# Kernel tuning notes

Hardware: AMD Instinct MI355X
Metric: run time of the kernel (lower is better)

The kernel has to match this reference:

```python
import jax, jax.numpy as jnp
from jax import lax
import numpy as np

D_MODEL = 1024
BATCH = 8
SEQ = 2048
DEPTH = 2
DEC_BATCH = 128
DEC_SEQ = 8
PAST_LEN = 16384

N_EVEN = (DEPTH + 1) // 2
N_ODD = DEPTH // 2
MIX_HALF = D_MODEL // 2
A_WIDTH = MIX_HALF
CONV_W = 3
B_KDIM = 128
B_VDIM = 128
B_HEADS = MIX_HALF // B_VDIM
C_KDIM = 128
C_VDIM = 128
C_HEADS = MIX_HALF // C_VDIM
D_HDIM = 64
D_HEADS = MIX_HALF // D_HDIM
D_WIDTH = D_HEADS * D_HDIM
D_W_RANK = 64
D_A_RANK = 64
D_G_RANK = 128
D_FF = ((8 * D_MODEL // 3 + 127) // 128) * 128
N_MEM = 256
X_HEADS = 4
X_HDIM = D_MODEL // X_HEADS

CHUNK = 64
NORM_EPS = 1e-6
RWKV_GN_EPS = 64e-5
ROPE_BASE = 10000.0

EVEN_SIZES = (A_WIDTH, A_WIDTH, A_WIDTH, B_HEADS * B_KDIM, B_HEADS * B_KDIM, B_HEADS * B_VDIM, B_HEADS * B_VDIM)
C_SIZES = (C_HEADS * C_KDIM, C_HEADS * C_KDIM, C_HEADS * C_VDIM, C_HEADS * C_VDIM)
D_SIZES = (D_WIDTH, D_WIDTH, D_WIDTH, D_W_RANK, D_A_RANK, D_G_RANK)
EVEN_IN = sum(EVEN_SIZES)
C_IN = sum(C_SIZES)
D_IN = sum(D_SIZES)
ODD_IN = C_IN + D_IN
EVEN_OUT = A_WIDTH + B_HEADS * B_VDIM
ODD_OUT = C_HEADS * C_VDIM + D_WIDTH


def _split(t, sizes):
    idx = np.cumsum(np.array(sizes))[:-1].tolist()
    return jnp.split(t, idx, axis=-1)


def _heads(t, n):
    return t.reshape(t.shape[:-1] + (n, t.shape[-1] // n))


def _merge(t):
    return t.reshape(t.shape[:-2] + (t.shape[-2] * t.shape[-1],))


def rmsnorm(x, g):
    xf = x.astype(jnp.float32)
    y = xf * lax.rsqrt(jnp.mean(xf * xf, axis=-1, keepdims=True) + NORM_EPS)
    return (y * g.astype(jnp.float32)).astype(x.dtype)


def _head_rmsnorm(o, g):
    o = o * lax.rsqrt(jnp.mean(o * o, axis=-1, keepdims=True) + NORM_EPS)
    return _merge(o) * g.astype(jnp.float32)


def swiglu(x, w_gu, w_down):
    gate, up = jnp.split(x @ w_gu, 2, axis=-1)
    return (jax.nn.silu(gate) * up) @ w_down


def _rope(t, pos):
    half = t.shape[-1] // 2
    inv = ROPE_BASE ** (-jnp.arange(half, dtype=jnp.float32) / half)
    ang = pos.astype(jnp.float32)[:, None] * inv[None, :]
    cos = jnp.cos(ang)[None, :, None, :]
    sin = jnp.sin(ang)[None, :, None, :]
    t1, t2 = t[..., :half], t[..., half:]
    return jnp.concatenate([t1 * cos - t2 * sin, t1 * sin + t2 * cos], axis=-1)


def _chunk_len(T):
    return CHUNK if T % CHUNK == 0 else T


def _to_chunks(t, C):
    Bn, T, H, d = t.shape
    return t.reshape(Bn, T // C, C, H, d).transpose(1, 0, 3, 2, 4)


def _from_chunks(o):
    n, Bn, H, C, d = o.shape
    return o.transpose(1, 0, 3, 2, 4).reshape(Bn, n * C, H, d)


def gla_chunked(q, k, v, logf, S0):
    C = _chunk_len(q.shape[1])
    mask = jnp.tril(jnp.ones((C, C), dtype=bool))[:, :, None]

    def step(S, inp):
        qc, kc, vc, gc = inp
        b = jnp.cumsum(gc, axis=2)
        inter = jnp.einsum('bhck,bhkv->bhcv', qc * jnp.exp(b), S)
        diff = b[:, :, :, None, :] - b[:, :, None, :, :]
        dec = jnp.exp(jnp.where(mask, diff, -jnp.inf))
        att = jnp.einsum('bhik,bhjk,bhijk->bhij', qc, kc, dec)
        intra = jnp.einsum('bhij,bhjv->bhiv', att, vc)
        b_last = b[:, :, -1:, :]
        S = jnp.exp(b_last[:, :, 0, :])[..., None] * S + jnp.einsum(
            'bhck,bhcv->bhkv', kc * jnp.exp(b_last - b), vc)
        return S, inter + intra

    S, o = lax.scan(step, S0, (_to_chunks(q, C), _to_chunks(k, C), _to_chunks(v, C), _to_chunks(logf, C)))
    return _from_chunks(o), S


def retention_chunked(q, k, v, S0):
    C = _chunk_len(q.shape[1])
    lg = jnp.log1p(-jnp.exp2(-5.0 - jnp.arange(C_HEADS, dtype=jnp.float32)))[:, None]
    idx = jnp.arange(C, dtype=jnp.float32)
    q_dec = jnp.exp(lg * (idx + 1.0))[None, :, :, None]
    k_dec = jnp.exp(lg * (C - 1.0 - idx))[None, :, :, None]
    rel = idx[:, None] - idx[None, :]
    dmask = jnp.where(rel >= 0, jnp.exp(lg[:, :, None] * jnp.maximum(rel, 0.0)), 0.0)
    chunk_dec = jnp.exp(lg * C)[None, :, :, None]

    def step(S, inp):
        qc, kc, vc = inp
        inter = jnp.einsum('bhck,bhkv->bhcv', qc, S) * q_dec
        att = jnp.einsum('bhik,bhjk->bhij', qc, kc) * dmask
        intra = jnp.einsum('bhij,bhjv->bhiv', att, vc)
        S = chunk_dec * S + jnp.einsum('bhck,bhcv->bhkv', kc * k_dec, vc)
        return S, inter + intra

    S, o = lax.scan(step, S0, (_to_chunks(q, C), _to_chunks(k, C), _to_chunks(v, C)))
    return _from_chunks(o), S


def rwkv7_scan(r, w, k, v, a_vec, b_vec, S0):
    def step(S, inp):
        rt, wt, kt, vt, at, bt = inp
        sa = jnp.einsum('bhvk,bhk->bhv', S, at)
        S = S * wt[:, :, None, :] + sa[..., None] * bt[:, :, None, :] + vt[..., None] * kt[:, :, None, :]
        return S, jnp.einsum('bhvk,bhk->bhv', S, rt)

    xs = tuple(t.transpose(1, 0, 2, 3) for t in (r, w, k, v, a_vec, b_vec))
    S, o = lax.scan(step, S0, xs)
    return o.transpose(1, 0, 2, 3), S


def even_mixer(h, conv_buf, s_hgrn, w_in, w_out, conv_w, lb, gnorm):
    f32 = jnp.float32
    p = (h @ w_in).astype(f32)
    v_a, b_a, c_a, q_b, f_b, i_b, g_b = _split(p, EVEN_SIZES)
    u = c_a * v_a
    T = u.shape[1]
    ext = jnp.concatenate([conv_buf.astype(f32), u], axis=1)
    cw = conv_w.astype(f32)
    conv = sum(ext[:, j:j + T] * cw[j] for j in range(CONV_W))
    y_a = b_a * conv
    new_buf = ext[:, T:]
    lbf = lb.astype(f32)
    f = lbf + (1.0 - lbf) * jax.nn.sigmoid(f_b)
    q = _heads(jax.nn.silu(q_b), B_HEADS)
    k = _heads(1.0 - f, B_HEADS)
    logf = _heads(jnp.log(f), B_HEADS)
    v = _heads(i_b, B_HEADS)
    o, s_new = gla_chunked(q, k, v, logf, s_hgrn.astype(f32))
    y_b = _head_rmsnorm(o, gnorm) * jax.nn.silu(g_b)
    y = jnp.concatenate([y_a, y_b], axis=-1).astype(h.dtype) @ w_out
    return y, new_buf, s_new


def odd_mixer(h, pos, s_ret, s_rwkv, shift_prev, w_in, w_out, ret_gnorm, mu, w0, w2, a0, a2, g2,
              k_k, k_a, r_k, lnx_g, lnx_b):
    f32 = jnp.float32
    p = (h @ w_in).astype(f32)
    pc, pd = p[..., :C_IN], p[..., C_IN:]
    q, k, v, g = _split(pc, C_SIZES)
    q = _rope(_heads(q, C_HEADS), pos)
    k = _rope(_heads(k, C_HEADS), pos) * (C_KDIM ** -0.5)
    o_c, s_ret_new = retention_chunked(q, k, _heads(v, C_HEADS), s_ret.astype(f32))
    y_c = _head_rmsnorm(o_c, ret_gnorm) * jax.nn.silu(g)
    prev = jnp.concatenate([shift_prev.astype(f32)[:, None], pd[:, :-1]], axis=1)
    pm = pd + mu.astype(f32) * (prev - pd)
    r, kd, vd, w_dn, a_dn, g_dn = _split(pm, D_SIZES)
    w_log = -jax.nn.softplus(-(w0.astype(f32) + jnp.tanh(w_dn) @ w2.astype(f32))) - 0.5
    decay = jnp.exp(-jnp.exp(w_log))
    a = jax.nn.sigmoid(a0.astype(f32) + a_dn @ a2.astype(f32))
    gate = jax.nn.sigmoid(g_dn) @ g2.astype(f32)
    kk = _heads(kd * k_k.astype(f32), D_HEADS)
    kk = kk / jnp.maximum(jnp.linalg.norm(kk, axis=-1, keepdims=True), 1e-12)
    kd = kd * (1.0 + (a - 1.0) * k_a.astype(f32))
    r_h, k_h, v_h, a_h = (_heads(t, D_HEADS) for t in (r, kd, vd, a))
    o_d, s_rwkv_new = rwkv7_scan(r_h, _heads(decay, D_HEADS), k_h, v_h, -kk, kk * a_h, s_rwkv.astype(f32))
    mean = jnp.mean(o_d, axis=-1, keepdims=True)
    var = jnp.mean(jnp.square(o_d - mean), axis=-1, keepdims=True)
    on = _merge((o_d - mean) * lax.rsqrt(var + RWKV_GN_EPS)) * lnx_g.astype(f32) + lnx_b.astype(f32)
    bonus = _merge(jnp.sum(r_h * k_h * r_k.astype(f32), axis=-1, keepdims=True) * v_h)
    y_d = (on + bonus) * gate
    y = jnp.concatenate([y_c, y_d], axis=-1).astype(h.dtype) @ w_out
    return y, s_ret_new, s_rwkv_new, pd[:, -1]


def mem_kv(mem, mem_g, w_kv):
    k, v = jnp.split(rmsnorm(mem, mem_g) @ w_kv, 2, axis=-1)
    return _heads(k, X_HEADS), _heads(v, X_HEADS)


def cross_attend(h, mk, mv, wq, wo):
    q = _heads(h @ wq, X_HEADS)
    s = jnp.einsum('bthd,bmhd->bhtm', q, mk.astype(q.dtype)).astype(jnp.float32) * (X_HDIM ** -0.5)
    pr = jax.nn.softmax(s, axis=-1).astype(h.dtype)
    o = jnp.einsum('bhtm,bmhd->bthd', pr, mv.astype(h.dtype))
    return _merge(o) @ wo


def trunk(x, pos0, conv_buf, s_hgrn, s_ret, s_rwkv, s_shift, mem_k, mem_v, prm):
    T = x.shape[1]
    pos = pos0 + jnp.arange(T, dtype=jnp.int32)
    lb_all = jnp.cumsum(jax.nn.softmax(prm['hgrn_lb'].astype(jnp.float32), axis=0), axis=0)
    n_conv, n_hgrn, n_ret, n_rwkv, n_shift = [], [], [], [], []
    for l in range(DEPTH):
        x = x + 0.5 * swiglu(rmsnorm(x, prm['ffn1_norm'][l]), prm['ffn1_w_gu'][l], prm['ffn1_w_down'][l])
        h = rmsnorm(x, prm['mix_norm'][l])
        j = l // 2
        if l % 2 == 0:
            y, cb, sh = even_mixer(h, conv_buf[j], s_hgrn[j], prm['even_w_in'][j], prm['even_w_out'][j],
                                   prm['conv_w'][j], lb_all[j], prm['hgrn_gnorm'][j])
            n_conv.append(cb.astype(x.dtype))
            n_hgrn.append(sh.astype(x.dtype))
        else:
            y, sr, sw, ss = odd_mixer(h, pos, s_ret[j], s_rwkv[j], s_shift[j], prm['odd_w_in'][j],
                                      prm['odd_w_out'][j], prm['ret_gnorm'][j], prm['rwkv_mu'][j],
                                      prm['rwkv_w0'][j], prm['rwkv_w2'][j], prm['rwkv_a0'][j],
                                      prm['rwkv_a2'][j], prm['rwkv_g2'][j], prm['rwkv_k_k'][j],
                                      prm['rwkv_k_a'][j], prm['rwkv_r_k'][j], prm['rwkv_lnx_g'][j],
                                      prm['rwkv_lnx_b'][j])
            n_ret.append(sr.astype(x.dtype))
# ... rest of the reference not shown
```

## Files before the change

kernel.hip:

```cpp
#include <hip/hip_runtime.h>
#include <hip/hip_cooperative_groups.h>
#include <cstdio>
#include <cstdint>
namespace pg8 {
#define PG8_LAS __attribute__((address_space(3)))
typedef unsigned short bf16_t;
typedef short bf16x8 __attribute__((ext_vector_type(8)));
typedef float f32x4 __attribute__((ext_vector_type(4)));
typedef unsigned u32x4 __attribute__((ext_vector_type(4)));
constexpr int BM = 256, BK = 64, HALF = 128, HTB = HALF * BK * 2  , STAGE_BYTES = 8 * HTB, NXCD = 8, WGM = 8;

__host__ __device__ __forceinline__ int lds_byte(int r, int c) { const int st = (r >> 4) * 2 + (c >> 5), rr = r & 15, cc = c & 31, ob = rr * 64 + cc * 2; return st * 1024 + (ob ^ (((ob >> 9) & 1) << 5)); }
__host__ __device__ __forceinline__ void stage_rc(int b, int& R, int& C) { const int st = b / 1024, sb = b % 1024, swz = sb ^ (((sb >> 9) & 1) << 5); R = (st >> 1) * 16 + swz / 64; C = (st & 1) * 32 + (swz % 64) / 2; }
__host__ __device__ __forceinline__ int perm32(int rho) { const int n = rho >> 4, i = rho & 15; return 8 * (i >> 2) + 4 * n + (i & 3); }

struct Unit { int pm, pn, ks; };
struct Gemm { const bf16_t* A; const bf16_t* Bt; int M, N, K, ld; };

struct StaticOrder {
    int nM, nN, nwg, G, c, S;
    __host__ __device__ void init(int M, int N, int G_, int c_, int S_ = 1) { nM = M / BM; nN = N / BM; nwg = nM * nN; G = G_; c = c_; S = S_; }
    __host__ __device__ bool next(int i, Unit& u) const {
        const long L = (long)i * G + c;
        if (S > 1) { if (L >= (long)nwg * S) return false; const int r = (int)(L % nwg); u.ks = (int)(L / nwg); u.pm = r / nN; u.pn = r % nN; return true; }
// ... 7 lines not shown
    __device__ __forceinline__ void done(const Unit&) const {}
};

__device__ __forceinline__ unsigned cvt_pk_bf16(float lo, float hi) { unsigned r; asm volatile("v_cvt_pk_bf16_f32 %0, %1, %2" : "=v"(r) : "v"(lo), "v"(hi)); return r; }
typedef unsigned u32x2 __attribute__((ext_vector_type(2)));
__device__ __forceinline__ float fsigmoid(float x) { return __builtin_amdgcn_rcpf(1.f + __builtin_amdgcn_exp2f(-1.4426950408889634f * x)); }
__device__ __forceinline__ float fsilu(float x) { return x * fsigmoid(x); }
typedef unsigned long long ssq_t;
__device__ __forceinline__ ssq_t ssq_fix(float s) { return (ssq_t)(s * 16777216.0f); }
__device__ __forceinline__ float ssq_val(ssq_t v) { return (float)(unsigned)(v >> 32) * 256.0f + (float)(unsigned)v * (1.0f / 16777216.0f); }
enum EpiMode { EM_SWIGLU = 0, EM_SCALE = 1, EM_RESID = 2, EM_MEMKV = 3, EM_PARTIAL = 4 };
struct EpiAny {
    static constexpr bool AFTER_DRAIN = false;
    static constexpr int RED_OFF = 139264 + 1024 + 8192;
    int mode;
    __device__ __forceinline__ bool perm() const { return mode <= EM_SCALE; }
    void* p0; const float* p1; const float* p2; void* p3; int ldc; float scale;
    __device__ __forceinline__ void operator()(const f32x4 (&acc)[2][2][4][2], const Unit& u, int wr, int wc, int fr_, int fq_) const {
        int fr = fr_, fq = fq_; asm volatile("" : "+v"(fr), "+v"(fq));
        bf16_t* const O = (bf16_t*)p0; const ssq_t* const ssq = (const ssq_t*)p1;
        bf16_t* const xb = (bf16_t*)p0; ssq_t* const ssq_out = (ssq_t*)p3;
        float* const outk = (float*)p0; float* const outv = outk + 4194304; bf16_t* const kb = (bf16_t*)p3; bf16_t* const vt = kb + 4194304;
        const int rl0 = wr * 64 + fr;
        if (mode == EM_SWIGLU) {
            typedef float f32x2e __attribute__((ext_vector_type(2)));
            const int col0 = u.pn * HALF + wc * 32 + 8 * fq;
            float rsv[8];
#pragma unroll
            for (int q = 0; q < 8; ++q) rsv[q] = ssq_val(ssq[u.pm * BM + rl0 + (q >> 2) * HALF + (q & 3) * 16]);
#pragma unroll
            for (int ai = 0; ai < 2; ++ai)
// ... 23 lines not shown
            for (int q = 0; q < 8; ++q) rsv[q] = ssq ? ssq_val(ssq[u.pm * BM + rl0 + (q >> 2) * HALF + (q & 3) * 16]) : 0.f;
#pragma unroll
            for (int ai = 0; ai < 2; ++ai)
#pragma unroll
                for (int m = 0; m < 4; ++m) {
                    const int row = u.pm * BM + rl0 + ai * HALF + m * 16;
                    const float rs = ssq ? __builtin_amdgcn_rsqf(rsv[ai * 4 + m] * (1.0f / 1024.0f) + 1e-6f) : 1.0f;
#pragma unroll
                    for (int bj = 0; bj < 2; ++bj) {
                        const f32x4 v0 = acc[ai][bj][m][0] * rs, v1 = acc[ai][bj][m][1] * rs;
                        u32x4 w; w.x = cvt_pk_bf16(v0[0], v0[1]); w.y = cvt_pk_bf16(v0[2], v0[3]); w.z = cvt_pk_bf16(v1[0], v1[1]); w.w = cvt_pk_bf16(v1[2], v1[3]);
                        *(u32x4*)(O + (size_t)row * ldc + col0 + bj * HALF) = w;
                    }
                }
        } else if (mode == EM_RESID) {
            const int col0 = u.pn * BM + wc * 32 + 4 * fq;
            bf16_t* const xrow = xb + (size_t)(u.pm * BM) * 1024;
#pragma unroll
            for (int ai = 0; ai < 2; ++ai) {
                u32x2 xr[4][2][2];
#pragma unroll
                for (int m = 0; m < 4; ++m)
#pragma unroll
                    for (int bj = 0; bj < 2; ++bj)
#pragma unroll
                        for (int n = 0; n < 2; ++n) xr[m][bj][n] = *(const u32x2*)(xrow + (size_t)(rl0 + ai * HALF + m * 16) * 1024 + col0 + bj * HALF + n * 16);
#pragma unroll
                for (int m = 0; m < 4; ++m) {
                    const int rl = rl0 + ai * HALF + m * 16; const int row = u.pm * BM + rl;
                    float s = 0.f;
#pragma unroll
                    for (int bj = 0; bj < 2; ++bj)
#pragma unroll
                        for (int n = 0; n < 2; ++n) {
                            const int c = col0 + bj * HALF + n * 16;
                            const u32x2 q = xr[m][bj][n];
                            const f32x4 xi = {__uint_as_float(q.x << 16), __uint_as_float(q.x & 0xffff0000u), __uint_as_float(q.y << 16), __uint_as_float(q.y & 0xffff0000u)};
                            const f32x4 v = xi + acc[ai][bj][m][n] * scale;
                            s += (v[0] * v[0] + v[1] * v[1]) + (v[2] * v[2] + v[3] * v[3]);
                            u32x2 w; w.x = cvt_pk_bf16(v[0], v[1]); w.y = cvt_pk_bf16(v[2], v[3]);
                            *(u32x2*)(xrow + (size_t)rl * 1024 + c) = w;
                        }
                    s += __shfl_xor(s, 16); s += __shfl_xor(s, 32);
                    if (fq == 0) __hip_atomic_fetch_add(ssq_out + row, ssq_fix(s), __ATOMIC_RELAXED, __HIP_MEMORY_SCOPE_AGENT);
                }
            }
        } else if (mode == EM_PARTIAL) {
            bf16_t* slab = (bf16_t*)p0 + ((size_t)((u.pm * 4 + u.pn) * ldc + u.ks) * 8 + (wr * 4 + wc)) * (32 * 64 * 4) + (fq * 16 + fr) * 4;
            float one = 1.0f; asm volatile("" : "+v"(one));
#pragma unroll
            for (int ai = 0; ai < 2; ++ai)
#pragma unroll
                for (int bj = 0; bj < 2; ++bj)
#pragma unroll
                    for (int m = 0; m < 4; ++m)
#pragma unroll
                        for (int n = 0; n < 2; ++n) { const f32x4 v = acc[ai][bj][m][n] * one; u32x2 w; w.x = cvt_pk_bf16(v[0], v[1]); w.y = cvt_pk_bf16(v[2], v[3]);
                            *(u32x2*)(slab + (((ai * 2 + bj) * 4 + m) * 2 + n) * 256) = w; }
        } else {
            const int col0 = u.pn * BM + wc * 32 + 4 * fq;
            float rsv[8];
#pragma unroll
            for (int q = 0; q < 8; ++q) rsv[q] = ssq_val(ssq[u.pm * BM + rl0 + (q >> 2) * HALF + (q & 3) * 16]);
            const bool isv = ((u.pn * BM) & 2047) >= 1024;
            PG8_LAS bf16_t* const patch = (PG8_LAS bf16_t*)(size_t)(RED_OFF + (wr * 4 + wc) * 640);
#pragma unroll
            for (int ai = 0; ai < 2; ++ai)
#pragma unroll
                for (int m = 0; m < 4; ++m) {
                    const int row = u.pm * BM + rl0 + ai * HALF + m * 16;
                    const float rs = __builtin_amdgcn_rsqf(rsv[ai * 4 + m] * (1.0f / 1024.0f) + 1e-6f);
#pragma unroll
                    for (int bj = 0; bj < 2; ++bj)
#pragma unroll
                        for (int n = 0; n < 2; ++n) {
                            const int cg = col0 + bj * HALF + n * 16; const int l = cg >> 11, c = cg & 1023;
                            const f32x4 v = acc[ai][bj][m][n] * rs;
                            float* dst = (isv ? outv : outk) + ((size_t)l * 2048 + row) * 1024 + c;
                            *(f32x4*)dst = v;
                            const unsigned q0 = cvt_pk_bf16(v[0], v[1]), q1 = cvt_pk_bf16(v[2], v[3]);
                            if (!isv) { u32x2 w; w.x = q0; w.y = q1; *(u32x2*)(kb + ((size_t)l * 2048 + row) * 1024 + c) = w; }
                            else {
                                PG8_LAS bf16_t* pw = patch + (4 * fq) * 20 + fr;
                                pw[0] = (bf16_t)(q0 & 0xffffu); pw[20] = (bf16_t)(q0 >> 16); pw[40] = (bf16_t)(q1 & 0xffffu); pw[60] = (bf16_t)(q1 >> 16);
                                asm volatile("s_waitcnt lgkmcnt(0)" ::: "memory");
                                const u32x2 tv = *(const PG8_LAS u32x2*)(patch + fr * 20 + 4 * fq);
                                asm volatile("s_waitcnt lgkmcnt(0)" ::: "memory");
                                const int R0 = u.pm * BM + wr * 64 + ai * HALF + m * 16, C0 = (u.pn * BM + wc * 32 + bj * HALF + n * 16) & 1023;
                                const int rr = R0 + 4 * fq, b = rr >> 8, mm = rr & 255, cc = C0 + fr, h = cc >> 8, d = cc & 255;
                                *(u32x2*)(vt + ((((size_t)l * 8 + b) * 4 + h) * 256 + d) * 256 + mm) = tv;
                            }
                        }
                }
        }
    }
    template <class... T> __device__ __forceinline__ void fused(T&&...) const {}
};

template <class Epi, class Sched, bool ALIGN_EPI = false, bool SP2 = false>
__device__ __forceinline__ void gemm_phase(PG8_LAS unsigned char* lds, const Gemm g, const Sched& S, const Epi& E, int wave0) {
    int tid_l = wave0 * 64 + (int)__builtin_amdgcn_mbcnt_hi(~0u, __builtin_amdgcn_mbcnt_lo(~0u, 0u)); asm volatile("" : "+v"(tid_l));
    const int tid = tid_l, wid = __builtin_amdgcn_readfirstlane(tid >> 6), lane = tid & 63, wr = wid >> 2, wc = wid & 3, fr = lane & 15, fq = lane >> 4;
    const int K = g.K, LD = g.ld, nt = K / BK;
    unsigned voffA[2], voffB[2];
#pragma unroll
    for (int i = 0; i < 2; ++i) { int R, C; stage_rc(tid * 16 + i * 8192, R, C); const int Rb = E.perm() ? ((R & ~31) + perm32(R & 31)) : R;
        voffA[i] = (unsigned)(R * LD + C) * 2u; voffB[i] = (unsigned)(Rb * LD + C) * 2u; }
// ... 158 lines not shown
constexpr size_t WS_AP = WS_LB + al((size_t)MT * 1536 * 2);
constexpr size_t WS_MEMB = WS_AP + al((size_t)MT * 256 * 2);
constexpr size_t WS_KB = WS_MEMB + al((size_t)2048 * D * 2);
constexpr size_t WS_VT = WS_KB + al((size_t)2 * 2048 * D * 2);
constexpr size_t WS_RREC = WS_VT + al((size_t)2 * 2048 * D * 2);
constexpr size_t WS_RGB = WS_RREC + al((size_t)9216 * 18432);
constexpr size_t WS_SLAB = WS_RGB + al((size_t)9216 * 16 * 64 * 4);
constexpr size_t WS_END = WS_SLAB + al((size_t)16 * 11 * 262144);
static_assert(WS_VT - WS_KB == 4194304 * 2 && O_MVP - O_MKP == 4194304, "epilogue layout assumptions");
constexpr int CW_BAR = 4096;

constexpr int MAIN_BYTES = 139264;
constexpr int LDSCTL_OFF = MAIN_BYTES, MISC_OFF = LDSCTL_OFF + 320;
constexpr int PRM_OFF = MAIN_BYTES + 1024;
constexpr int LDS_BYTES = 160 * 1024;
static_assert(LDS_BYTES <= 160 * 1024 && pg8::EpiAny::RED_OFF == PRM_OFF + 8192 && pg8::EpiAny::RED_OFF + 8 * 640 <= LDS_BYTES, "LDS");

#define RLX_AGENT __ATOMIC_RELAXED, __HIP_MEMORY_SCOPE_AGENT
__device__ __forceinline__ int lane_id_v() { int x; asm volatile("v_mbcnt_lo_u32_b32 %0, -1, 0\n\tv_mbcnt_hi_u32_b32 %0, -1, %0" : "=v"(x)); return x; }
__device__ __forceinline__ float bf2f(bf16 u) { return __uint_as_float((unsigned)u << 16); }
__device__ __forceinline__ void unpack8(const u32x4v w, float (&f)[8]) {
    f[0] = __uint_as_float(w.x << 16); f[1] = __uint_as_float(w.x & 0xffff0000u); f[2] = __uint_as_float(w.y << 16); f[3] = __uint_as_float(w.y & 0xffff0000u);
    f[4] = __uint_as_float(w.z << 16); f[5] = __uint_as_float(w.z & 0xffff0000u); f[6] = __uint_as_float(w.w << 16); f[7] = __uint_as_float(w.w & 0xffff0000u);
}
__device__ __forceinline__ unsigned f2bf(float f) { unsigned u = __builtin_bit_cast(unsigned, f); return (u + 0x7fffu + ((u >> 16) & 1u)) >> 16; }
__device__ __forceinline__ unsigned pk2(float lo, float hi) { return f2bf(lo) | (f2bf(hi) << 16); }
template <int CTRL> __device__ __forceinline__ float dpp_f(float x) { return __builtin_bit_cast(float, __builtin_amdgcn_update_dpp(0, __builtin_bit_cast(int, x), CTRL, 0xF, 0xF, true)); }
__device__ __forceinline__ float wave_sum(float v) {
    v += dpp_f<0xB1>(v); v += dpp_f<0x4E>(v); v += dpp_f<0x141>(v); v += dpp_f<0x140>(v);
    const int iv = __builtin_bit_cast(int, v);
    return (__builtin_bit_cast(float, __builtin_amdgcn_readlane(iv, 0)) + __builtin_bit_cast(float, __builtin_amdgcn_readlane(iv, 16))) +
// ... 934 lines not shown
    const int lane = tid & 63, wave = __builtin_amdgcn_readfirstlane(tid >> 6), r32 = lane & 31, hh = lane >> 5;
    const int cu0 = (b * 8 + h) * 128, hc = h * 64 + lane;
    LAS unsigned char* recb = lds;
    LAS float* obuf = (LAS float*)(lds + 7 * REC_BYTES);
    const RwkvPar pr = rwkv_params(a, hc);
    f32x16 Sacc[2];
#pragma unroll
    for (int kt = 0; kt < 2; ++kt)
#pragma unroll
        for (int r = 0; r < 16; ++r) Sacc[kt][r] = 0.f;
    for (int i = tid; i < 6 * REC_BYTES / 16; i += NTHR) *(LAS u32x4v*)(recb + i * 16) = *(const u32x4v*)(RREC + (size_t)cu0 * REC_BYTES + i * 16);
    LAS unsigned* gbuf = (LAS unsigned*)(lds + PRM_OFF);
    for (int i = tid; i < 3 * 4096 / 16; i += NTHR) *(LAS u32x4v*)((LAS unsigned char*)gbuf + i * 16) = *(const u32x4v*)((const unsigned char*)RGB + (size_t)cu0 * 4096 + i * 16);
    __syncthreads();
    if (wave < 2) {
        R2Frags F0, F1;
        rwkv_r2_load(F0, recb, wave, r32, hh);
#define R2_SCAN(c, FC, FN) do { \
            f32x16 O_; rwkv_r2_issue(FC, recb + ((c) % 7) * REC_BYTES, hh, Sacc, O_); \
            asm volatile("" ::: "memory");        \
            if ((c) + 1 < 128) rwkv_r2_load(FN, recb + (((c) + 1) % 7) * REC_BYTES, wave, r32, hh);         \
            rwkv_r2_store(O_, obuf + ((c) & 1) * 1024, wave, r32, hh); \
            R2_BAR(); \
        } while (0)
#pragma unroll 1
        for (int c = 0; c < 128; c += 2) { R2_SCAN(c, F0, F1); R2_SCAN(c + 1, F1, F0); }
#undef R2_SCAN
    } else if (wave < 6) {
        R2_BAR();
#pragma unroll 1
        for (int c = 1; c < 128; ++c) {
            if (DO_POST) {
                const LAS float* ob = obuf + ((c & 1) ^ 1) * 1024; const LAS unsigned* gb = gbuf + ((c - 1) % 5) * 1024;
                float o[4]; unsigned gw[4]; float part[8];
#pragma unroll
                for (int tt = 0; tt < 4; ++tt) { const int tl = (wave - 2) * 4 + tt; o[tt] = ob[tl * 64 + lane]; gw[tt] = gb[tl * 64 + lane]; part[2 * tt] = o[tt]; part[2 * tt + 1] = o[tt] * o[tt]; }
                const int red = __builtin_bit_cast(int, reduce8(part, lane));
#pragma unroll
                for (int tt = 0; tt < 4; ++tt) {
                    const int tl = (wave - 2) * 4 + tt;
                    const int i1 = 2 * tt, i2 = 2 * tt + 1;
                    const float s1 = __builtin_bit_cast(float, __builtin_amdgcn_readlane(red, ((i1 & 4) ? 32 : 0) + ((i1 & 2) ? 16 : 0) + ((i1 & 1) ? 8 : 0)));
// ... 69 lines not shown
    const int lane = tid & 63, w = tid >> 6, ai = w >> 2, m = w & 3, fr = lane & 15, fq = lane >> 4;
    for (int task = bxl; task < 128; task += Gl) {
        const int tile = task >> 3, wid = task & 7, pm = tile >> 2, pn = tile & 3, wr = wid >> 2, wc = wid & 3;
        f32x4 v[2][2];
#pragma unroll
        for (int bj = 0; bj < 2; ++bj)
#pragma unroll
            for (int n = 0; n < 2; ++n) v[bj][n] = (f32x4){0.f, 0.f, 0.f, 0.f};
        u32x2v ld[S][2][2];
#pragma unroll
        for (int ks = 0; ks < S; ++ks) {
            const bf16* sp = slab + ((size_t)(tile * S + ks) * 8 + wid) * (32 * 64 * 4) + lane * 4;
#pragma unroll
            for (int bj = 0; bj < 2; ++bj)
#pragma unroll
                for (int n = 0; n < 2; ++n) ld[ks][bj][n] = *(const u32x2v*)(sp + (((ai * 2 + bj) * 4 + m) * 2 + n) * 256);
        }
#pragma unroll
        for (int ks = 0; ks < S; ++ks)
#pragma unroll
            for (int bj = 0; bj < 2; ++bj)
#pragma unroll
                for (int n = 0; n < 2; ++n) { const u32x2v q = ld[ks][bj][n];
                    v[bj][n] += (f32x4){__uint_as_float(q.x << 16), __uint_as_float(q.x & 0xffff0000u), __uint_as_float(q.y << 16), __uint_as_float(q.y & 0xffff0000u)}; }
        const int rl = pm * 256 + ai * 128 + wr * 64 + m * 16 + fr, row = MP + rl;
        const int col0 = pn * 256 + wc * 32 + 4 * fq;
        if (mode == pg8::EM_RESID) {
            float s = 0.f; u32x2v xiv[2][2];
#pragma unroll
            for (int bj = 0; bj < 2; ++bj)
#pragma unroll
// ... 81 lines not shown
    for (int mt = 0; mt < 8; ++mt) {
#pragma unroll
        for (int r = 0; r < 16; ++r) { const float p = __builtin_amdgcn_exp2f((S[mt][r] - mx) * c2); S[mt][r] = p; lsum += p; }
#pragma unroll
        for (int sp = 0; sp < 2; ++sp) {
            u32x4v pw; pw.x = pg8::cvt_pk_bf16(S[mt][8 * sp + 0], S[mt][8 * sp + 1]); pw.y = pg8::cvt_pk_bf16(S[mt][8 * sp + 2], S[mt][8 * sp + 3]);
            pw.z = pg8::cvt_pk_bf16(S[mt][8 * sp + 4], S[mt][8 * sp + 5]); pw.w = pg8::cvt_pk_bf16(S[mt][8 * sp + 6], S[mt][8 * sp + 7]);
            pf[mt][sp] = __builtin_bit_cast(bf16x8, pw);
        }
    }
    lsum += __shfl_xor(lsum, 32);
    const float il = 1.0f / lsum;
    attn_stage_tile<8>(VTp + (((size_t)l * 8 + b) * 4 + h) * 65536, 256, lds, tid);
    __syncthreads();
    const LAS unsigned char* vl = lds + r32 * 528 + 8 * hh;
    bf16* op = O + (size_t)(row0 + r32) * D + h * 256 + 4 * hh;
#pragma unroll 1
    for (int dg = 0; dg < 2; ++dg) {
        f32x16 acc[4];
#pragma unroll
        for (int q = 0; q < 4; ++q)
#pragma unroll
            for (int r = 0; r < 16; ++r) acc[q][r] = 0.f;
        const LAS unsigned char* vb = vl + dg * 4 * 32 * 528;
#pragma unroll
        for (int mt = 0; mt < 8; ++mt) {
#pragma unroll
            for (int sp = 0; sp < 2; ++sp) {
                const int m0 = mt * 32 + 16 * sp;
#pragma unroll
                for (int q = 0; q < 4; ++q) {
                    const LAS unsigned char* vq = vb + q * 32 * 528 + m0 * 2;
                    const s16x4 lo = *(const LAS s16x4*)vq, hi = *(const LAS s16x4*)(vq + 16);
                    const bf16x8 vf = (bf16x8){lo[0], lo[1], lo[2], lo[3], hi[0], hi[1], hi[2], hi[3]};
                    acc[q] = __builtin_amdgcn_mfma_f32_32x32x16_bf16(vf, pf[mt][sp], acc[q], 0, 0, 0);
                }
            }
            asm volatile("" ::: "memory");
        }
#pragma unroll
        for (int q = 0; q < 4; ++q)
#pragma unroll
            for (int g = 0; g < 4; ++g) {
                u32x2v wv; wv.x = pg8::cvt_pk_bf16(acc[q][4 * g] * il, acc[q][4 * g + 1] * il); wv.y = pg8::cvt_pk_bf16(acc[q][4 * g + 2] * il, acc[q][4 * g + 3] * il);
                *(u32x2v*)(op + (dg * 4 + q) * 32 + 8 * g) = wv;
            }
    }
    __syncthreads();
}
__device__ __forceinline__ void attn_sample_unit(int l, int b, int h, const bf16* Q, const float* CK, const float* CV, bf16* O, LAS unsigned char* lds, int tid) {
    const int lane = tid & 63, w = tid >> 6;
    LAS float* red = (LAS float*)lds;
    LAS float* ml = red + 16384;
    float qv[8][4];
#pragma unroll
    for (int t = 0; t < 8; ++t) { const u32x2v qq = *(const u32x2v*)(Q + (size_t)(MP + b * 8 + t) * D + h * 256 + 4 * lane);
        qv[t][0] = __uint_as_float(qq.x << 16); qv[t][1] = __uint_as_float(qq.x & 0xffff0000u); qv[t][2] = __uint_as_float(qq.y << 16); qv[t][3] = __uint_as_float(qq.y & 0xffff0000u); }
    const size_t base = (((size_t)l * 128 + b) * 256 + w * 32) * D + h * 256 + 4 * lane;
    const float* kbase = CK + base; const float* vbase = CV + base;
    float sc[32];
    f32x4 vr[16];
#pragma unroll
    for (int bt = 0; bt < 4; ++bt) {
        f32x4 kr[8];
#pragma unroll
        for (int i = 0; i < 8; ++i) kr[i] = *(const f32x4*)(kbase + (size_t)(bt * 8 + i) * D);
        if (bt < 2) {
#pragma unroll
            for (int i = 0; i < 8; ++i) vr[bt * 8 + i] = *(const f32x4*)(vbase + (size_t)(bt * 8 + i) * D);
        }
#pragma unroll
        for (int i = 0; i < 8; ++i) {
            float part[8];
#pragma unroll
            for (int t = 0; t < 8; ++t) part[t] = (qv[t][0] * kr[i].x + qv[t][1] * kr[i].y) + (qv[t][2] * kr[i].z + qv[t][3] * kr[i].w);
            sc[bt * 8 + i] = reduce8(part, lane) * 0.0625f;
        }
    }
    f32x4 vr2[16];
#pragma unroll
    for (int i = 0; i < 16; ++i) vr2[i] = *(const f32x4*)(vbase + (size_t)(16 + i) * D);
    float mx = sc[0];
#pragma unroll
    for (int i = 1; i < 32; ++i) mx = fmaxf(mx, sc[i]);
    float lsum = 0.f;
#pragma unroll
    for (int i = 0; i < 32; ++i) { sc[i] = fexp(sc[i] - mx); lsum += sc[i]; }
    f32x4 acc[8];
#pragma unroll
    for (int t = 0; t < 8; ++t) acc[t] = (f32x4){0.f, 0.f, 0.f, 0.f};
// ... 109 lines not shown
            for (int cu4 = bxl; cu4 < NRC / 4; cu4 += Gl) rwkv_r1_unit4(cu4, KA, B_PB, B_LB, WSP + WS_RREC, (float*)(WSP + WS_RGB), lds, tid);
            GRID_BAR();
            for (int r2 = 0; r2 < REP_R2; ++r2)
            if (bxl < 64) rwkv_r2_prompt(bxl >> 3, bxl & 7, KA, WSP + WS_RREC, (const float*)(WSP + WS_RGB), B_YM, lds, tid);
            else {
                for (int u = bxl - 64; u < 1024; u += Gl - 64) rwkv_r2_sample(u >> 3, u & 7, KA, WSP + WS_RREC, (const float*)(WSP + WS_RGB), B_YM, lds, tid);
                for (int i = bxl - 64; i < NCHP; i += Gl - 64) ret_c64(i, B_PB, B_SB, KA->in[I_RGN], B_YM, prm, lds, tid);
            }
            GRID_BAR();
            if (REP_R2B) { if (bxl < 64) rwkv_r2_prompt<true>(bxl >> 3, bxl & 7, KA, WSP + WS_RREC, (const float*)(WSP + WS_RGB), B_YM, lds, tid); GRID_BAR(); }
        }
        if (k == 6) {
            const int ll = l;
#pragma unroll 1
            for (int ph = 0; ph < 2; ++ph) {
                if (((ph ^ (bxl >> 3)) & 1) == 0) attn_prompt_unit(ll, bxl & 7, (bxl >> 3) & 3, bxl >> 5, B_QB, B_KB, B_VT, B_OB, lds, tid);
                else for (int i = bxl; i < 512; i += Gl) attn_sample_unit(ll, i >> 2, i & 3, B_QB, KA->in[I_CMK], KA->in[I_CMV], B_OB, lds, tid);
            }
            GRID_BAR();
        }
        NEW_E();
        const void* gA; const void* gB; int gM = MT, gN = D, gK = D;
        switch (k) {
        case -1: E.mode = pg8::EM_MEMKV; E.p1 = SSQM; E.p0 = KA->out + O_MKP; E.p3 = B_KB;
            gA = WSP + WS_MEMB; gB = WSP + WS_WKV; gM = 2048; gN = 4096; break;
        case 0: case 7: E.mode = pg8::EM_SWIGLU; E.p0 = B_HB; E.ldc = FF; E.p1 = (const float*)(ssq_l + (k == 0 ? 0 : 3) * (size_t)MT);
            gA = B_XB; gB = WSP + (k == 0 ? WS_GU1 : WS_GU2) + l * SZ_GU; gN = NGU; break;
        case 1: case 8: E.mode = pg8::EM_RESID; E.scale = 0.5f; E.p0 = B_XB; E.p3 = ssq_l + (k == 1 ? 1 : 4) * (size_t)MT;
            gA = B_HB; gB = WSP + (k == 1 ? WS_DN1 : WS_DN2) + l * SZ_DN; gK = FF; break;
        case 2: E.mode = pg8::EM_SCALE; E.p0 = B_PB; E.ldc = PLD; E.p1 = (const float*)(ssq_l + 1 * (size_t)MT);
            gA = B_XB; gB = WSP + WS_WIN + l * SZ_WIN; gN = (l == 0 ? EIN : OIN); break;
        case 3: E.mode = pg8::EM_SCALE; E.p0 = B_LB; E.ldc = 1536; E.p1 = nullptr;
            gA = B_AP; gB = WSP + WS_LORA; gN = 1536; gK = 256; break;
        case 4: E.mode = pg8::EM_RESID; E.scale = 1.0f; E.p0 = B_XB; E.p3 = ssq_l + 2 * (size_t)MT;
            gA = B_YM; gB = WSP + WS_WOUT + l * SZ_SQ; break;
        case 5: E.mode = pg8::EM_SCALE; E.p0 = B_QB; E.ldc = D; E.p1 = (const float*)(ssq_l + 2 * (size_t)MT);
            gA = B_XB; gB = WSP + WS_WQ + l * SZ_SQ; break;
        default:   E.mode = pg8::EM_RESID; E.scale = 1.0f; E.p0 = B_XB; E.p3 = ssq_l + 3 * (size_t)MT;
            gA = B_OB; gB = WSP + WS_WO + l * SZ_SQ; break;
        }
#ifndef X_NO_GEMM
        const bool tail = (k == 1 || k == 8);
        const bool ride = (l == 0 && k == 4 && G == 256);
#pragma unroll 1
        for (int pass = 0; pass < ((tail || ride) ? 2 : 1); ++pass) {
            int gG = G, gC = bx, gS = 1, gLD = gK;
            if (tail && pass == 0) gM = MP;
            if (tail && pass == 1) {
                gS = 11; pg8::EpiAny E2 = E; E2.mode = pg8::EM_PARTIAL; E2.p0 = WSP + WS_SLAB; E2.ldc = gS; E = E2;
                gA = (const bf16*)gA + (size_t)MP * gK; gM = MS; gLD = gK; gK = gK / gS;
            }
            if (ride && pass == 1) {
                pg8::EpiAny E2 = E; E2.mode = pg8::EM_MEMKV; E2.p1 = SSQM; E2.p0 = KA->out + O_MKP; E2.p3 = B_KB; E = E2;
                gA = WSP + WS_MEMB; gB = WSP + WS_WKV; gM = 2048; gN = 4096; gK = D; gLD = D; gG = 128; gC = (bx >= 16 && bx < 144) ? bx - 16 : 128;
            }
            RUN_GEMM(gA, gB, gM, gN, gK, gLD, gS, gG, gC);
        }
        if (REP_GEMM_K >= 0 && k == REP_GEMM_K) { RUN_GEMM(gA, gB, gM, gN, gK, gK, 1, G, bx); }
        if (l == 0 && G == 256) {
            unsigned wm = 0u; int wb0 = 256;
            if (k == 0) { wm = WMASK_T0; wb0 = 216; } else if (k == 2) { wm = WMASK_T2; wb0 = 184; } else if (k == 4) { wm = WMASK_T4; wb0 = 144; }
            else if (k == 5) { wm = WMASK_T5; wb0 = 16; } else if (k == 6) { wm = WMASK_T6; wb0 = 16; }
            if (wm != 0u && bx >= wb0) convert_weights(KA, lds, wm, (bx - wb0) * NWAVES + (tid >> 6), (256 - wb0) * NWAVES, tid);
        }
        if (tail) {
            GRID_BAR();
            pg8::ssq_t* so = SSQ + (size_t)(4 * l) * MT + (size_t)(k == 1 ? 1 : 4) * MT;
            tail_combine<11>(pg8::EM_RESID, (const bf16*)(WSP + WS_SLAB), B_XB, so, 0.5f, nullptr, 0, nullptr, bxl, Gl, tid);
        }
#endif
        if (step == 0) continue;
        GRID_BAR();
    }
#undef tid
#undef gtid
    {
        const pg8::ssq_t* fs = SSQ + (size_t)8 * MT; const float* fg = KA->in[I_FN];
        const int tidf = tid0; const int lane = tidf & 63, wave = tidf >> 6;
        const int gw = vcu * NWAVES + wave, NGW = G * NWAVES;
        for (int m0 = gw; m0 < MT; m0 += 2 * NGW) {
            u32x2v xv[2][4]; float rs[2]; bool ok[2];
#pragma unroll
            for (int q = 0; q < 2; ++q) { const int m = m0 + q * NGW; ok[q] = m < MT; const int mm = ok[q] ? m : m0; rs[q] = pg8::ssq_val(fs[mm]);
// ... 39 lines not shown
```

Before: 2.619 ms.

## Widen epilogue stores, replace tail grid barrier with flag counters, extend split-K tails

Result: faster. 2.451 ms, median of 2 (-6.4%).

```diff
diff --git a/kernel.hip b/kernel.hip
--- a/kernel.hip
+++ b/kernel.hip
@@ -45,7 +45,7 @@
     static constexpr bool AFTER_DRAIN = false;
     static constexpr int RED_OFF = 139264 + 1024 + 8192;
     int mode;
-    __device__ __forceinline__ bool perm() const { return mode <= EM_SCALE; }
+    __device__ __forceinline__ bool perm() const { return mode != EM_PARTIAL; }
     void* p0; const float* p1; const float* p2; void* p3; int ldc; float scale;
     __device__ __forceinline__ void operator()(const f32x4 (&acc)[2][2][4][2], const Unit& u, int wr, int wc, int fr_, int fq_) const {
         int fr = fr_, fq = fq_; asm volatile("" : "+v"(fr), "+v"(fq));
@@ -99,33 +99,29 @@
                     }
                 }
         } else if (mode == EM_RESID) {
-            const int col0 = u.pn * BM + wc * 32 + 4 * fq;
+            const int col0 = u.pn * BM + wc * 32 + 8 * fq;
             bf16_t* const xrow = xb + (size_t)(u.pm * BM) * 1024;
 #pragma unroll
             for (int ai = 0; ai < 2; ++ai) {
-                u32x2 xr[4][2][2];
+                u32x4 xr[4][2];
 #pragma unroll
                 for (int m = 0; m < 4; ++m)
 #pragma unroll
-                    for (int bj = 0; bj < 2; ++bj)
-#pragma unroll
-                        for (int n = 0; n < 2; ++n) xr[m][bj][n] = *(const u32x2*)(xrow + (size_t)(rl0 + ai * HALF + m * 16) * 1024 + col0 + bj * HALF + n * 16);
+                    for (int bj = 0; bj < 2; ++bj) xr[m][bj] = *(const u32x4*)(xrow + (size_t)(rl0 + ai * HALF + m * 16) * 1024 + col0 + bj * HALF);
 #pragma unroll
                 for (int m = 0; m < 4; ++m) {
                     const int rl = rl0 + ai * HALF + m * 16; const int row = u.pm * BM + rl;
                     float s = 0.f;
 #pragma unroll
-                    for (int bj = 0; bj < 2; ++bj)
-#pragma unroll
-                        for (int n = 0; n < 2; ++n) {
-                            const int c = col0 + bj * HALF + n * 16;
-                            const u32x2 q = xr[m][bj][n];
-                            const f32x4 xi = {__uint_as_float(q.x << 16), __uint_as_float(q.x & 0xffff0000u), __uint_as_float(q.y << 16), __uint_as_float(q.y & 0xffff0000u)};
-                            const f32x4 v = xi + acc[ai][bj][m][n] * scale;
-                            s += (v[0] * v[0] + v[1] * v[1]) + (v[2] * v[2] + v[3] * v[3]);
-                            u32x2 w; w.x = cvt_pk_bf16(v[0], v[1]); w.y = cvt_pk_bf16(v[2], v[3]);
-                            *(u32x2*)(xrow + (size_t)rl * 1024 + c) = w;
-                        }
+                    for (int bj = 0; bj < 2; ++bj) {
+                        const u32x4 q = xr[m][bj];
+                        const f32x4 x0 = {__uint_as_float(q.x << 16), __uint_as_float(q.x & 0xffff0000u), __uint_as_float(q.y << 16), __uint_as_float(q.y & 0xffff0000u)};
+                        const f32x4 x1 = {__uint_as_float(q.z << 16), __uint_as_float(q.z & 0xffff0000u), __uint_as_float(q.w << 16), __uint_as_float(q.w & 0xffff0000u)};
+                        const f32x4 v0 = x0 + acc[ai][bj][m][0] * scale, v1 = x1 + acc[ai][bj][m][1] * scale;
+                        s += ((v0[0] * v0[0] + v0[1] * v0[1]) + (v0[2] * v0[2] + v0[3] * v0[3])) + ((v1[0] * v1[0] + v1[1] * v1[1]) + (v1[2] * v1[2] + v1[3] * v1[3]));
+                        u32x4 w; w.x = cvt_pk_bf16(v0[0], v0[1]); w.y = cvt_pk_bf16(v0[2], v0[3]); w.z = cvt_pk_bf16(v1[0], v1[1]); w.w = cvt_pk_bf16(v1[2], v1[3]);
+                        *(u32x4*)(xrow + (size_t)rl * 1024 + col0 + bj * HALF) = w;
+                    }
                     s += __shfl_xor(s, 16); s += __shfl_xor(s, 32);
                     if (fq == 0) __hip_atomic_fetch_add(ssq_out + row, ssq_fix(s), __ATOMIC_RELAXED, __HIP_MEMORY_SCOPE_AGENT);
                 }
@@ -141,14 +137,15 @@
                     for (int m = 0; m < 4; ++m)
 #pragma unroll
                         for (int n = 0; n < 2; ++n) { const f32x4 v = acc[ai][bj][m][n] * one; u32x2 w; w.x = cvt_pk_bf16(v[0], v[1]); w.y = cvt_pk_bf16(v[2], v[3]);
-                            *(u32x2*)(slab + (((ai * 2 + bj) * 4 + m) * 2 + n) * 256) = w; }
+                            __hip_atomic_store((unsigned long long*)(slab + (((ai * 2 + bj) * 4 + m) * 2 + n) * 256), ((unsigned long long)w.y << 32) | (unsigned long long)w.x, __ATOMIC_RELAXED, __HIP_MEMORY_SCOPE_AGENT); }
         } else {
-            const int col0 = u.pn * BM + wc * 32 + 4 * fq;
+            const int col0 = u.pn * BM + wc * 32 + 8 * fq;
             float rsv[8];
 #pragma unroll
             for (int q = 0; q < 8; ++q) rsv[q] = ssq_val(ssq[u.pm * BM + rl0 + (q >> 2) * HALF + (q & 3) * 16]);
             const bool isv = ((u.pn * BM) & 2047) >= 1024;
-            PG8_LAS bf16_t* const patch = (PG8_LAS bf16_t*)(size_t)(RED_OFF + (wr * 4 + wc) * 640);
+            PG8_LAS bf16_t* const patch = (PG8_LAS bf16_t*)(size_t)(RED_OFF + (wr * 4 + wc) * 1280);
+            const int lane_ = fq * 16 + fr, cidx = lane_ >> 1, half = lane_ & 1;
 #pragma unroll
             for (int ai = 0; ai < 2; ++ai)
 #pragma unroll
@@ -156,26 +153,27 @@
                     const int row = u.pm * BM + rl0 + ai * HALF + m * 16;
                     const float rs = __builtin_amdgcn_rsqf(rsv[ai * 4 + m] * (1.0f / 1024.0f) + 1e-6f);
 #pragma unroll
-                    for (int bj = 0; bj < 2; ++bj)
-#pragma unroll
-                        for (int n = 0; n < 2; ++n) {
-                            const int cg = col0 + bj * HALF + n * 16; const int l = cg >> 11, c = cg & 1023;
-                            const f32x4 v = acc[ai][bj][m][n] * rs;
-                            float* dst = (isv ? outv : outk) + ((size_t)l * 2048 + row) * 1024 + c;
-                            *(f32x4*)dst = v;
-                            const unsigned q0 = cvt_pk_bf16(v[0], v[1]), q1 = cvt_pk_bf16(v[2], v[3]);
-                            if (!isv) { u32x2 w; w.x = q0; w.y = q1; *(u32x2*)(kb + ((size_t)l * 2048 + row) * 1024 + c) = w; }
-                            else {
-                                PG8_LAS bf16_t* pw = patch + (4 * fq) * 20 + fr;
-                                pw[0] = (bf16_t)(q0 & 0xffffu); pw[20] = (bf16_t)(q0 >> 16); pw[40] = (bf16_t)(q1 & 0xffffu); pw[60] = (bf16_t)(q1 >> 16);
-                                asm volatile("s_waitcnt lgkmcnt(0)" ::: "memory");
-                                const u32x2 tv = *(const PG8_LAS u32x2*)(patch + fr * 20 + 4 * fq);
-                                asm volatile("s_waitcnt lgkmcnt(0)" ::: "memory");
-                                const int R0 = u.pm * BM + wr * 64 + ai * HALF + m * 16, C0 = (u.pn * BM + wc * 32 + bj * HALF + n * 16) & 1023;
-                                const int rr = R0 + 4 * fq, b = rr >> 8, mm = rr & 255, cc = C0 + fr, h = cc >> 8, d = cc & 255;
-                                *(u32x2*)(vt + ((((size_t)l * 8 + b) * 4 + h) * 256 + d) * 256 + mm) = tv;
-                            }
+                    for (int bj = 0; bj < 2; ++bj) {
+                        const int cg = col0 + bj * HALF; const int l = cg >> 11, c = cg & 1023;
+                        const f32x4 v0 = acc[ai][bj][m][0] * rs, v1 = acc[ai][bj][m][1] * rs;
+                        float* dst = (isv ? outv : outk) + ((size_t)l * 2048 + row) * 1024 + c;
+                        *(f32x4*)dst = v0; *(f32x4*)(dst + 4) = v1;
+                        const unsigned q0 = cvt_pk_bf16(v0[0], v0[1]), q1 = cvt_pk_bf16(v0[2], v0[3]), q2 = cvt_pk_bf16(v1[0], v1[1]), q3 = cvt_pk_bf16(v1[2], v1[3]);
+                        if (!isv) { u32x4 w; w.x = q0; w.y = q1; w.z = q2; w.w = q3; *(u32x4*)(kb + ((size_t)l * 2048 + row) * 1024 + c) = w; }
+                        else {
+                            PG8_LAS bf16_t* pw = patch + (8 * fq) * 20 + fr;
+                            pw[0] = (bf16_t)(q0 & 0xffffu); pw[20] = (bf16_t)(q0 >> 16); pw[40] = (bf16_t)(q1 & 0xffffu); pw[60] = (bf16_t)(q1 >> 16);
+                            pw[80] = (bf16_t)(q2 & 0xffffu); pw[100] = (bf16_t)(q2 >> 16); pw[120] = (bf16_t)(q3 & 0xffffu); pw[140] = (bf16_t)(q3 >> 16);
+                            asm volatile("s_waitcnt lgkmcnt(0)" ::: "memory");
+                            const PG8_LAS u32x2* pr = (const PG8_LAS u32x2*)(patch + cidx * 20 + 8 * half);
+                            const u32x2 t0 = pr[0], t1 = pr[1];
+                            asm volatile("s_waitcnt lgkmcnt(0)" ::: "memory");
+                            const int R0 = u.pm * BM + wr * 64 + ai * HALF + m * 16, C0 = (u.pn * BM + wc * 32 + bj * HALF) & 1023;
+                            const int rr = R0 + 8 * half, b = rr >> 8, mm = rr & 255, cc = C0 + cidx, h = cc >> 8, d = cc & 255;
+                            u32x4 w; w.x = t0.x; w.y = t0.y; w.z = t1.x; w.w = t1.y;
+                            *(u32x4*)(vt + ((((size_t)l * 8 + b) * 4 + h) * 256 + d) * 256 + mm) = w;
                         }
+                    }
                 }
         }
     }
@@ -364,7 +362,7 @@
 constexpr int LDSCTL_OFF = MAIN_BYTES, MISC_OFF = LDSCTL_OFF + 320;
 constexpr int PRM_OFF = MAIN_BYTES + 1024;
 constexpr int LDS_BYTES = 160 * 1024;
-static_assert(LDS_BYTES <= 160 * 1024 && pg8::EpiAny::RED_OFF == PRM_OFF + 8192 && pg8::EpiAny::RED_OFF + 8 * 640 <= LDS_BYTES, "LDS");
+static_assert(LDS_BYTES <= 160 * 1024 && pg8::EpiAny::RED_OFF == PRM_OFF + 8192 && pg8::EpiAny::RED_OFF + 8 * 1280 <= LDS_BYTES, "LDS");
 
 #define RLX_AGENT __ATOMIC_RELAXED, __HIP_MEMORY_SCOPE_AGENT
 __device__ __forceinline__ int lane_id_v() { int x; asm volatile("v_mbcnt_lo_u32_b32 %0, -1, 0\n\tv_mbcnt_hi_u32_b32 %0, -1, %0" : "=v"(x)); return x; }
@@ -1329,6 +1327,7 @@
     for (int i = tid; i < 3 * 4096 / 16; i += NTHR) *(LAS u32x4v*)((LAS unsigned char*)gbuf + i * 16) = *(const u32x4v*)((const unsigned char*)RGB + (size_t)cu0 * 4096 + i * 16);
     __syncthreads();
     if (wave < 2) {
+        __builtin_amdgcn_s_setprio(3);
         R2Frags F0, F1;
         rwkv_r2_load(F0, recb, wave, r32, hh);
 #define R2_SCAN(c, FC, FN) do { \
@@ -1341,6 +1340,7 @@
 #pragma unroll 1
         for (int c = 0; c < 128; c += 2) { R2_SCAN(c, F0, F1); R2_SCAN(c + 1, F1, F0); }
 #undef R2_SCAN
+        __builtin_amdgcn_s_setprio(0);
     } else if (wave < 6) {
         R2_BAR();
 #pragma unroll 1
@@ -1440,7 +1440,9 @@
 #pragma unroll
             for (int bj = 0; bj < 2; ++bj)
 #pragma unroll
-                for (int n = 0; n < 2; ++n) ld[ks][bj][n] = *(const u32x2v*)(sp + (((ai * 2 + bj) * 4 + m) * 2 + n) * 256);
+                for (int n = 0; n < 2; ++n) {
+                    const unsigned long long q_ = __hip_atomic_load((const unsigned long long*)(sp + (((ai * 2 + bj) * 4 + m) * 2 + n) * 256), __ATOMIC_RELAXED, __HIP_MEMORY_SCOPE_AGENT);
+                    ld[ks][bj][n].x = (unsigned)q_; ld[ks][bj][n].y = (unsigned)(q_ >> 32); }
         }
 #pragma unroll
         for (int ks = 0; ks < S; ++ks)
@@ -1552,7 +1554,7 @@
     attn_stage_tile<8>(VTp + (((size_t)l * 8 + b) * 4 + h) * 65536, 256, lds, tid);
     __syncthreads();
     const LAS unsigned char* vl = lds + r32 * 528 + 8 * hh;
-    bf16* op = O + (size_t)(row0 + r32) * D + h * 256 + 4 * hh;
+    bf16* orow = O + (size_t)(row0 + r32) * D + h * 256;
 #pragma unroll 1
     for (int dg = 0; dg < 2; ++dg) {
         f32x16 acc[4];
@@ -1579,9 +1581,15 @@
 #pragma unroll
         for (int q = 0; q < 4; ++q)
 #pragma unroll
-            for (int g = 0; g < 4; ++g) {
-                u32x2v wv; wv.x = pg8::cvt_pk_bf16(acc[q][4 * g] * il, acc[q][4 * g + 1] * il); wv.y = pg8::cvt_pk_bf16(acc[q][4 * g + 2] * il, acc[q][4 * g + 3] * il);
-                *(u32x2v*)(op + (dg * 4 + q) * 32 + 8 * g) = wv;
+            for (int g2 = 0; g2 < 2; ++g2) {
+                const int ga = 8 * g2, gb = 8 * g2 + 4;
+                unsigned ax = pg8::cvt_pk_bf16(acc[q][ga] * il, acc[q][ga + 1] * il), ay = pg8::cvt_pk_bf16(acc[q][ga + 2] * il, acc[q][ga + 3] * il);
+                unsigned bx = pg8::cvt_pk_bf16(acc[q][gb] * il, acc[q][gb + 1] * il), by = pg8::cvt_pk_bf16(acc[q][gb + 2] * il, acc[q][gb + 3] * il);
+                asm volatile("s_nop 1" : "+v"(ax), "+v"(bx), "+v"(ay), "+v"(by));
+                { auto r_ = __builtin_amdgcn_permlane32_swap(ax, bx, false, false); ax = r_[0]; bx = r_[1]; }
+                { auto r_ = __builtin_amdgcn_permlane32_swap(ay, by, false, false); ay = r_[0]; by = r_[1]; }
+                u32x4v wv; wv.x = ax; wv.y = ay; wv.z = bx; wv.w = by;
+                *(u32x4v*)(orow + (dg * 4 + q) * 32 + 16 * g2 + 8 * hh) = wv;
             }
     }
     __syncthreads();
@@ -1610,8 +1618,9 @@
 #pragma unroll
         for (int i = 0; i < 8; ++i) {
             float part[8];
-#pragma unroll
-            for (int t = 0; t < 8; ++t) part[t] = (qv[t][0] * kr[i].x + qv[t][1] * kr[i].y) + (qv[t][2] * kr[i].z + qv[t][3] * kr[i].w);
+            const f32x2 klo = {kr[i].x, kr[i].y}, khi = {kr[i].z, kr[i].w};
+#pragma unroll
+            for (int t = 0; t < 8; ++t) { const f32x2 ql = {qv[t][0], qv[t][1]}, qh = {qv[t][2], qv[t][3]}; f32x2 a2 = ql * klo; a2 = qh * khi + a2; part[t] = a2.x + a2.y; }
             sc[bt * 8 + i] = reduce8(part, lane) * 0.0625f;
         }
     }
@@ -1751,7 +1760,7 @@
             const int ll = l;
 #pragma unroll 1
             for (int ph = 0; ph < 2; ++ph) {
-                if (((ph ^ (bxl >> 3)) & 1) == 0) attn_prompt_unit(ll, bxl & 7, (bxl >> 3) & 3, bxl >> 5, B_QB, B_KB, B_VT, B_OB, lds, tid);
+                if (((ph ^ (bxl >> 3)) & 1) == 0) attn_prompt_unit(ll, bxl >> 5, (bxl >> 3) & 3, bxl & 7, B_QB, B_KB, B_VT, B_OB, lds, tid);
                 else for (int i = bxl; i < 512; i += Gl) attn_sample_unit(ll, i >> 2, i & 3, B_QB, KA->in[I_CMK], KA->in[I_CMV], B_OB, lds, tid);
             }
             GRID_BAR();
@@ -1777,21 +1786,32 @@
             gA = B_OB; gB = WSP + WS_WO + l * SZ_SQ; break;
         }
 #ifndef X_NO_GEMM
-        const bool tail = (k == 1 || k == 8);
+        const bool tail11 = (k == 1 || k == 8);
+        const bool tail4 = (l == 1 && G == 256 && (k == 4 || k == 5 || k == 6));
+        const bool tail = tail11 || tail4;
         const bool ride = (l == 0 && k == 4 && G == 256);
+        const int tS = tail11 ? 11 : 4;
+        unsigned* tflag = ctl + 8192 + 64 * (l * 9 + k);
+        const pg8::EpiAny Emain = E; const void* gAmain = gA; const int gKmain = gK;
 #pragma unroll 1
         for (int pass = 0; pass < ((tail || ride) ? 2 : 1); ++pass) {
             int gG = G, gC = bx, gS = 1, gLD = gK;
-            if (tail && pass == 0) gM = MP;
-            if (tail && pass == 1) {
-                gS = 11; pg8::EpiAny E2 = E; E2.mode = pg8::EM_PARTIAL; E2.p0 = WSP + WS_SLAB; E2.ldc = gS; E = E2;
+            if (tail && pass == 0) {
+                gS = tS; pg8::EpiAny E2 = E; E2.mode = pg8::EM_PARTIAL; E2.p0 = WSP + WS_SLAB; E2.ldc = gS; E = E2;
                 gA = (const bf16*)gA + (size_t)MP * gK; gM = MS; gLD = gK; gK = gK / gS;
             }
+            if (tail && pass == 1) { E = Emain; gA = gAmain; gK = gKmain; gLD = gKmain; gM = MP; }
             if (ride && pass == 1) {
                 pg8::EpiAny E2 = E; E2.mode = pg8::EM_MEMKV; E2.p1 = SSQM; E2.p0 = KA->out + O_MKP; E2.p3 = B_KB; E = E2;
                 gA = WSP + WS_MEMB; gB = WSP + WS_WKV; gM = 2048; gN = 4096; gK = D; gLD = D; gG = 128; gC = (bx >= 16 && bx < 144) ? bx - 16 : 128;
             }
             RUN_GEMM(gA, gB, gM, gN, gK, gLD, gS, gG, gC);
+            if (tail && pass == 0) {
+                asm volatile("s_waitcnt vmcnt(0)" ::: "memory");
+                __syncthreads();
+                const int nit = 16 * tS, mine = (bx < nit) ? (nit - bx + G - 1) / G : 0;
+                if (tid0 == 0 && mine > 0) (void)xb_add(tflag, (unsigned)mine);
+            }
         }
         if (REP_GEMM_K >= 0 && k == REP_GEMM_K) { RUN_GEMM(gA, gB, gM, gN, gK, gK, 1, G, bx); }
         if (l == 0 && G == 256) {
@@ -1800,10 +1820,14 @@
             else if (k == 5) { wm = WMASK_T5; wb0 = 16; } else if (k == 6) { wm = WMASK_T6; wb0 = 16; }
             if (wm != 0u && bx >= wb0) convert_weights(KA, lds, wm, (bx - wb0) * NWAVES + (tid >> 6), (256 - wb0) * NWAVES, tid);
         }
-        if (tail) {
-            GRID_BAR();
-            pg8::ssq_t* so = SSQ + (size_t)(4 * l) * MT + (size_t)(k == 1 ? 1 : 4) * MT;
-            tail_combine<11>(pg8::EM_RESID, (const bf16*)(WSP + WS_SLAB), B_XB, so, 0.5f, nullptr, 0, nullptr, bxl, Gl, tid);
+        const int cb0 = (Gl == 256) ? (tail11 ? 176 : 128) : 0, cG = Gl - cb0;
+        if (tail && bxl >= cb0) {
+            if (tid0 == 0) XB_SPIN(xb_ld(tflag) < (unsigned)(16 * tS), bar.bar);
+            __syncthreads();
+            pg8::ssq_t* so = SSQ + (size_t)(4 * l) * MT + (size_t)(k == 1 ? 1 : k == 4 ? 2 : k == 6 ? 3 : 4) * MT;
+            if (tail11) tail_combine<11>(pg8::EM_RESID, (const bf16*)(WSP + WS_SLAB), B_XB, so, 0.5f, nullptr, 0, nullptr, bxl - cb0, cG, tid);
+            else if (k == 5) tail_combine<4>(pg8::EM_SCALE, (const bf16*)(WSP + WS_SLAB), nullptr, nullptr, 0.f, B_QB, D, SSQ + (size_t)(4 * l) * MT + (size_t)2 * MT, bxl - cb0, cG, tid);
+            else tail_combine<4>(pg8::EM_RESID, (const bf16*)(WSP + WS_SLAB), B_XB, so, 1.0f, nullptr, 0, nullptr, bxl - cb0, cG, tid);
         }
 #endif
         if (step == 0) continue;
```
